# Kernel tuning notes

Measured on AMD Instinct MI355X. Metric: run time of the kernel, lower is better.

## Reference

```python
import math
import jax, jax.numpy as jnp
from jax import lax

D_MODEL = 1024
BATCH = 8
SEQ = 2048
DEPTH = 2
DEC_BATCH = 128
DEC_SEQ = 8

BRANCH_W = D_MODEL // 2
N_BRANCH = 4
HG_HEADS = 4
HG_DK = BRANCH_W // HG_HEADS
HG_DV = BRANCH_W // HG_HEADS
HG_CHUNK = 32
RW_HEAD = 64
RW_HEADS = BRANCH_W // RW_HEAD
RW_W_RANK = 64
RW_A_RANK = 64
RW_G_RANK = 128
RW_DECAY_SCALE = 0.606531
RW_GN_EPS = 64e-5
CF_WIDTH = 31
LRU_BLOCKS = 8
LRU_BW = BRANCH_W // LRU_BLOCKS
LRU_CONV = 4
LRU_C = 8.0
MLP_HIDDEN = 4 * D_MODEL
EPS = 1e-6

HG_COLS = 4 * BRANCH_W
RW_COLS = 3 * BRANCH_W + RW_W_RANK + RW_A_RANK + RW_G_RANK
CF_COLS = 2 * BRANCH_W
LRU_COLS = 2 * BRANCH_W
IN_COLS = HG_COLS + RW_COLS + CF_COLS + LRU_COLS


def rmsnorm(x, g):
    xf = x.astype(jnp.float32)
    y = xf * lax.rsqrt(jnp.mean(xf * xf, axis=-1, keepdims=True) + EPS)
    return (y * g.astype(jnp.float32)).astype(x.dtype)


def layernorm(x, g, b):
    xf = x.astype(jnp.float32)
    mu = jnp.mean(xf, axis=-1, keepdims=True)
    var = jnp.mean(jnp.square(xf - mu), axis=-1, keepdims=True)
    y = (xf - mu) * lax.rsqrt(var + 1e-5) * g.astype(jnp.float32) + b.astype(jnp.float32)
    return y.astype(x.dtype)


def causal_dwconv(buf, u, w, b):
    k = w.shape[0]
    full = jnp.concatenate([buf.astype(u.dtype), u], axis=1)
    y = lax.conv_general_dilated(full, w[:, None, :].astype(u.dtype), window_strides=(1,),
                                 padding="VALID", dimension_numbers=("NWC", "WIO", "NWC"),
                                 feature_group_count=u.shape[-1])
    return y + b.astype(u.dtype), full[:, -(k - 1):]


def hgrn2_chunked(q, k, logf, v, s0):
    bsz, t, h, _ = q.shape
    dv = v.shape[-1]
    c = math.gcd(t, HG_CHUNK)
    n = t // c

    def to_chunks(a):
        return a.reshape(bsz, n, c, h, a.shape[-1]).transpose(1, 0, 3, 2, 4)

    causal = jnp.tril(jnp.ones((c, c), dtype=bool))[:, :, None]

    def step(s, inp):
        qi, ki, fi, vi = inp
        b = jnp.cumsum(fi, axis=2)
        o_inter = jnp.einsum("bhtd,bhdv->bhtv", qi * jnp.exp(b), s)
        diff = b[:, :, :, None, :] - b[:, :, None, :, :]
        decay = jnp.exp(jnp.where(causal, diff, -jnp.inf))
        scores = jnp.sum(qi[:, :, :, None, :] * ki[:, :, None, :, :] * decay, axis=-1)
        o = o_inter + jnp.einsum("bhts,bhsv->bhtv", scores, vi)
        b_last = b[:, :, -1:, :]
        s_new = jnp.exp(b_last[:, :, 0, :])[..., None] * s + \
            jnp.einsum("bhsd,bhsv->bhdv", ki * jnp.exp(b_last - b), vi)
        return s_new, o

    s_fin, o = lax.scan(step, s0, tuple(map(to_chunks, (q, k, logf, v))))
    return o.transpose(1, 0, 3, 2, 4).reshape(bsz, t, h, dv), s_fin


def rwkv7_scan(r, w, k, v, kk, a, s0):
    def step(s, inp):
        rt, wt, kt, vt, kkt, at = inp
        sa = jnp.einsum("bhvk,bhk->bhv", s, -kkt)
        s = s * wt[:, :, None, :] + sa[..., None] * (kkt * at)[:, :, None, :] + vt[..., None] * kt[:, :, None, :]
        return s, jnp.einsum("bhvk,bhk->bhv", s, rt)

    xs = tuple(jnp.moveaxis(z, 1, 0) for z in (r, w, k, v, kk, a))
    s_fin, y = lax.scan(step, s0, xs)
    return jnp.moveaxis(y, 0, 1), s_fin


def _lin_combine(e1, e2):
    a1, b1 = e1
    a2, b2 = e2
    return a1 * a2, a2 * b1 + b2


def token_mixers(h, p, l, lb_l, s_hg, s_rw, s_shift, s_cf, s_lh, s_lc):
    bsz, t, _ = h.shape
    dt = h.dtype
    f32 = jnp.float32
    W = BRANCH_W
    proj = h @ p["w_in"][l]
    hg, rw, cf, lr = jnp.split(proj, [HG_COLS, HG_COLS + RW_COLS, HG_COLS + RW_COLS + CF_COLS], axis=-1)

    q, fz, iv, og = jnp.split(hg.astype(f32), 4, axis=-1)
    lb_l = lb_l.astype(f32)
    logf = jnp.log(lb_l + (1.0 - lb_l) * jax.nn.sigmoid(fz))
    kf = (1.0 - lb_l) * jax.nn.sigmoid(-fz)
    o, s_hg_new = hgrn2_chunked(jax.nn.silu(q).reshape(bsz, t, HG_HEADS, HG_DK),
                                kf.reshape(bsz, t, HG_HEADS, HG_DK),
                                logf.reshape(bsz, t, HG_HEADS, HG_DK),
                                iv.reshape(bsz, t, HG_HEADS, HG_DV), s_hg.astype(f32))
    o = o * lax.rsqrt(jnp.mean(o * o, axis=-1, keepdims=True) + EPS)
    y_hg = o.reshape(bsz, t, W) * p["hg_norm_g"][l] * jax.nn.silu(og)

    prev = jnp.concatenate([s_shift[:, None, :].astype(dt), rw[:, :-1]], axis=1)
    rwm = (rw + (prev - rw) * p["rw_mu"][l]).astype(f32)
    r, k, v, wd, ad, gd = jnp.split(rwm, [W, 2 * W, 3 * W, 3 * W + RW_W_RANK, 3 * W + RW_W_RANK + RW_A_RANK], axis=-1)
    log_w = -RW_DECAY_SCALE * jax.nn.sigmoid(p["rw_w0"][l] + jnp.tanh(wd) @ p["rw_w_up"][l])
    a = jax.nn.sigmoid(p["rw_a0"][l] + ad @ p["rw_a_up"][l])
    gate = jax.nn.sigmoid(gd) @ p["rw_g_up"][l]
    hr = lambda z: z.reshape(bsz, t, RW_HEADS, RW_HEAD)
    kk = hr(k * p["rw_k_k"][l])
    kk = kk / jnp.maximum(jnp.sqrt(jnp.sum(kk * kk, axis=-1, keepdims=True)), 1e-12)
    k = k * (1.0 + (a - 1.0) * p["rw_k_a"][l])
    y, s_rw_new = rwkv7_scan(hr(r), hr(jnp.exp(log_w)), hr(k), hr(v), kk, hr(a), s_rw.astype(f32))
    mu = jnp.mean(y, axis=-1, keepdims=True)
    var = jnp.mean(jnp.square(y - mu), axis=-1, keepdims=True)
    y = ((y - mu) * lax.rsqrt(var + RW_GN_EPS)).reshape(bsz, t, W) * p["rw_ln_g"][l] + p["rw_ln_b"][l]
    bonus = jnp.sum(hr(r * k * p["rw_r_k"][l]), axis=-1, keepdims=True) * hr(v)
    y_rw = (y + bonus.reshape(bsz, t, W)) * gate

    u = cf[..., :W] * jax.nn.sigmoid(cf[..., W:])
    yc, s_cf_new = causal_dwconv(s_cf, u, p["cf_dw"][l], p["cf_dw_b"][l])
    y_cf = jax.nn.silu(layernorm(yc, p["cf_ln_g"][l], p["cf_ln_b"][l]))

    xl, gl = lr[..., :W], lr[..., W:]
    xc, s_lc_new = causal_dwconv(s_lc, xl, p["lru_conv_w"][l], p["lru_conv_b"][l])
    xcf = xc.astype(f32)
    xb = xcf.reshape(bsz, t, LRU_BLOCKS, LRU_BW)
    rg = jax.nn.sigmoid(jnp.einsum("btnc,ncd->btnd", xb, p["lru_wa"][l]).reshape(bsz, t, W) + p["lru_ba"][l])
    ig = jax.nn.sigmoid(jnp.einsum("btnc,ncd->btnd", xb, p["lru_wx"][l]).reshape(bsz, t, W) + p["lru_bx"][l])
    log_a = -LRU_C * rg * jax.nn.softplus(-p["lru_lambda"][l].astype(f32))
    a_t = jnp.exp(log_a)
    b_t = jnp.sqrt(-jnp.expm1(2.0 * log_a)) * (ig * xcf)
    b_t = b_t.at[:, 0].add(a_t[:, 0] * s_lh.astype(f32))
    _, hs = lax.associative_scan(_lin_combine, (a_t, b_t), axis=1)
    y_lru = hs * jax.nn.gelu(gl.astype(f32))

    branches = jnp.stack([y_hg, y_rw, y_cf, y_lru], axis=2).astype(dt)
    bo = jnp.einsum("btkc,kcd->btkd", branches, p["w_branch"][l])
    gates = jax.nn.sigmoid((h @ p["w_gate"][l] + p["b_gate"][l]).reshape(bsz, t, N_BRANCH, D_MODEL))
    out = jnp.sum(gates * bo, axis=2) @ p["w_out"][l]
    new_states = (s_hg_new.astype(s_hg.dtype), s_rw_new.astype(s_rw.dtype), rw[:, -1].astype(s_shift.dtype),
                  s_cf_new.astype(s_cf.dtype), hs[:, -1].astype(s_lh.dtype), s_lc_new.astype(s_lc.dtype))
    return out, new_states


def trunk(x, c, states, p):
    sm = jax.nn.softmax(p["hg_lower"].astype(jnp.float32), axis=0)
    lb = jnp.cumsum(sm, axis=0) - sm[0]
    mod_c = jax.nn.silu(c)
    collected = [[] for _ in range(6)]
    for l in range(DEPTH):
        mod = mod_c @ p["ada_w"][l] + p["ada_b"][l]
        sh1, sc1, g1, sh2, sc2, g2 = [m[:, None, :] for m in jnp.split(mod, 6, axis=-1)]
        h = rmsnorm(x, p["norm_mix_g"][l]) * (1.0 + sc1) + sh1
        out, st_new = token_mixers(h, p, l, lb[l], *[s[l] for s in states])
        x = x + g1 * out
        h2 = rmsnorm(x, p["norm_mlp_g"][l]) * (1.0 + sc2) + sh2
        x = x + g2 * (jnp.square(jax.nn.relu(h2 @ p["w_mlp1"][l])) @ p["w_mlp2"][l])
        for lst, s in zip(collected, st_new):
            lst.append(s)
    y = rmsnorm(x, p["norm_final_g"])
    return y, [jnp.stack(lst, axis=0) for lst in collected]


def setup_inputs(seed: int = 0) -> dict:
    key = jax.random.key(seed)
    keys = jax.random.split(key, 64)
    ctr = [0]

    def nrm(shape, s):
        kk = keys[ctr[0]]
        ctr[0] += 1
        return s * jax.random.normal(kk, shape, jnp.float32)

    def unif(shape, lo, hi):
        kk = keys[ctr[0]]
        ctr[0] += 1
        return jax.random.uniform(kk, shape, jnp.float32, lo, hi)

    D, W, L = D_MODEL, BRANCH_W, DEPTH
    inp = {}
    inp["x_prompt"] = nrm((BATCH, SEQ, D), 1.0)
    inp["x_sample"] = nrm((DEC_BATCH, DEC_SEQ, D), 1.0)
    inp["state_hgrn"] = nrm((L, DEC_BATCH, HG_HEADS, HG_DK, HG_DV), 0.5)
    inp["state_rwkv"] = nrm((L, DEC_BATCH, RW_HEADS, RW_HEAD, RW_HEAD), 0.3)
    inp["state_rwkv_shift"] = nrm((L, DEC_BATCH, RW_COLS), 1.0)
    inp["state_conv"] = nrm((L, DEC_BATCH, CF_WIDTH - 1, W), 0.5)
    inp["state_lru_h"] = nrm((L, DEC_BATCH, W), 0.5)
    inp["state_lru_conv"] = nrm((L, DEC_BATCH, LRU_CONV - 1, W), 1.0)
    inp["c_prompt"] = nrm((BATCH, D), 1.0)
    inp["c_sample"] = nrm((DEC_BATCH, D), 1.0)
    inp["ada_w"] = nrm((L, D, 6 * D), 0.5 * D ** -0.5)
    inp["ada_b"] = nrm((L, 6 * D), 0.02)
    inp["norm_mix_g"] = 1.0 + nrm((L, D), 0.05)
    inp["norm_mlp_g"] = 1.0 + nrm((L, D), 0.05)
    inp["norm_final_g"] = 1.0 + nrm((D,), 0.05)
    inp["w_in"] = nrm((L, D, IN_COLS), D ** -0.5)
    inp["hg_lower"] = nrm((L, W), 0.1)
    inp["hg_norm_g"] = 1.0 + nrm((L, W), 0.05)
    inp["rw_mu"] = unif((L, RW_COLS), 0.0, 1.0)
    inp["rw_w0"] = nrm((L, W), 0.5)
    inp["rw_w_up"] = nrm((L, RW_W_RANK, W), 0.5 * RW_W_RANK ** -0.5)
# ... rest of the reference not shown
```

## Files before the change

kernel.hip:

```cpp
#include <hip/hip_runtime.h>
#include <hip/hip_cooperative_groups.h>
#include <cstdio>
#include <cstdint>
namespace cg = cooperative_groups;
namespace pg8 {
#define PG8_LAS __attribute__((address_space(3)))
typedef unsigned short bf16_t;
typedef short bf16x8 __attribute__((ext_vector_type(8)));
typedef float f32x4 __attribute__((ext_vector_type(4)));
typedef unsigned u32x4 __attribute__((ext_vector_type(4)));
constexpr int BM = 256, BK = 64, HALF = 128, HTB = HALF * BK * 2  , STAGE_BYTES = 8 * HTB, NXCD = 8, WGM = 8;

__host__ __device__ __forceinline__ int lds_byte(int r, int c) { const int st = (r >> 4) * 2 + (c >> 5), rr = r & 15, cc = c & 31, ob = rr * 64 + cc * 2; return st * 1024 + (ob ^ (((ob >> 9) & 1) << 5)); }
__host__ __device__ __forceinline__ void stage_rc(int b, int& R, int& C) { const int st = b / 1024, sb = b % 1024, swz = sb ^ (((sb >> 9) & 1) << 5); R = (st >> 1) * 16 + swz / 64; C = (st & 1) * 32 + (swz % 64) / 2; }
__host__ __device__ __forceinline__ int perm32(int rho) { const int n = rho >> 4, i = rho & 15; return 8 * (i >> 2) + 4 * n + (i & 3); }

struct Unit { int pm, pn; };
struct Gemm { const bf16_t* A; const bf16_t* Bt; int M, N, K; };

struct StaticOrder {
    int nM, nN, nwg, G, c;
    __host__ __device__ void init(int M, int N, int G_, int c_) { nM = M / BM; nN = N / BM; nwg = nM * nN; G = G_; c = c_; }
    __host__ __device__ bool next(int i, Unit& u) const {
        const long L = (long)i * G + c; if (L >= nwg) return false;
// ... 581 lines not shown
            { float rc[4], kc[4], vc[4], rp[4], kp[4], vp[4]; unpack4(C.rc, rc); unpack4(C.kc, kc); unpack4(C.vc, vc); unpack4(C.rp, rp); unpack4(C.kp, kp); unpack4(C.vp, vp);
              const f32x4 mr = *(const f32x4*)(mu + hc), mk = *(const f32x4*)(mu + 512 + hc), mv = *(const f32x4*)(mu + 1024 + hc);
#pragma unroll
              for (int i = 0; i < 4; ++i) { r4[i] = rc[i] + (rp[i] - rc[i]) * mr[i]; k4[i] = kc[i] + (kp[i] - kc[i]) * mk[i]; v4[i] = vc[i] + (vp[i] - vc[i]) * mv[i]; } }
            float wd[4], av[4], kkr[4]; float ssq = 0.f;
#pragma unroll
            for (int i = 0; i < 4; ++i) { wd[i] = __expf(-0.606531f * sigm(pw0[i] + lw[i])); av[i] = sigm(pa0[i] + la[i]); kkr[i] = k4[i] * pkk[i]; ssq += kkr[i] * kkr[i]; }
            ssq = red16(ssq); const float inv = 1.f / fmaxf(sqrtf(ssq), 1e-12f);
            float bon = 0.f; float k2[4], kkv[4], kav[4];
#pragma unroll
            for (int i = 0; i < 4; ++i) { kkv[i] = kkr[i] * inv; k2[i] = k4[i] * (1.f + (av[i] - 1.f) * pka[i]); kav[i] = kkv[i] * av[i]; bon += r4[i] * k2[i] * prk[i]; }
            *(LAS f32x4*)(SR + st * 64 + c4) = (f32x4){r4[0], r4[1], r4[2], r4[3]}; *(LAS f32x4*)(SW + st * 64 + c4) = (f32x4){wd[0], wd[1], wd[2], wd[3]};
            *(LAS f32x4*)(SK + st * 64 + c4) = (f32x4){k2[0], k2[1], k2[2], k2[3]}; *(LAS f32x4*)(SKK + st * 64 + c4) = (f32x4){kkv[0], kkv[1], kkv[2], kkv[3]};
            *(LAS f32x4*)(SKA + st * 64 + c4) = (f32x4){kav[0], kav[1], kav[2], kav[3]}; *(LAS f32x4*)(SV + st * 64 + c4) = (f32x4){v4[0], v4[1], v4[2], v4[3]};
            *(LAS f32x4*)(SG + st * 64 + c4) = lg;
            bon = red16(bon); if (sub == 0) SB[st] = bon;
        }
        if (t0 + 32 + st < T) rwkv_prefetch(P, PROJ, shs, smp, row0, t0 + 32 + st, sub, hc);
        LDS_BARRIER();
        if ((both || tid < 256) && !(mode & 2)) { const LAS float* b0 = SR + ks * 4; const LAS float* pv = SV + sv;
          RwVec A, B; rw_load(A, b0, pv);
          for (int t = 0; t < tc; t += 2) {
              rw_load(B, b0 + (t + 1) * 64, pv + (t + 1) * 64);
              const f32x2 ya = rw_step2(s0, s1, A);
              if (ks == 0) *(LAS f32x2*)(SY + t * 64 + sv) = ya;
              if (t + 2 < tc) rw_load(A, b0 + (t + 2) * 64, pv + (t + 2) * 64);
              const f32x2 yb = rw_step2(s0, s1, B);
              if (ks == 0) *(LAS f32x2*)(SY + (t + 1) * 64 + sv) = yb;
          } }
        RW_PF_WAIT(P);
        LDS_BARRIER();
        if (st < tc && (both || (sub >> 3) == half) && !(mode & 1)) {
            const f32x4 y4 = *(const LAS f32x4*)(SY + st * 64 + c4);
            const float sy = red8((y4[0] + y4[1]) + (y4[2] + y4[3])), sq = red8((y4[0] * y4[0] + y4[1] * y4[1]) + (y4[2] * y4[2] + y4[3] * y4[3]));
            if ((sub & 7) == 0) *(f32x2*)((float*)(a.ws + WS_RST) + (size_t)grow * 32 + h * 4 + (sub >> 3) * 2) = (f32x2){sy, sq};
            const float bon = SB[st];
            const f32x4 vv4 = *(const LAS f32x4*)(SV + st * 64 + c4), gg4 = *(const LAS f32x4*)(SG + st * 64 + c4);
            float c1[4], c2[4];
#pragma unroll
            for (int i = 0; i < 4; ++i) { c1[i] = plg[i] * gg4[i]; c2[i] = (plb[i] + bon * vv4[i]) * gg4[i]; }
            *(v2u*)(BR + (size_t)grow * 2048 + 512 + hc) = pack4(y4[0], y4[1], y4[2], y4[3]);
            bf16* GC = (bf16*)(a.ws + WS_G) + (size_t)grow * 1024;
            *(v2u*)(GC + hc) = pack4(c1[0], c1[1], c1[2], c1[3]); *(v2u*)(GC + 512 + hc) = pack4(c2[0], c2[1], c2[2], c2[3]);
        }
    }
    if ((both || tid < 256) && !(mode & 1)) { float* so = a.out + (smp ? O_RW_S : O_RW_P) + ((size_t)(l * Bg + bo) * 8 + h) * 4096 + sv * 64 + ks * 4;
      *(f32x4*)so = (f32x4){s0[0].x, s0[0].y, s0[1].x, s0[1].y}; *(f32x4*)(so + 64) = (f32x4){s1[0].x, s1[0].y, s1[1].x, s1[1].y}; }
    { float* sh = a.out + (smp ? O_SH_S : O_SH_P) + (size_t)(l * Bg + bo) * 1792; const bf16* pl = PROJ + (size_t)(row0 + T - 1) * INC + 2048;
      if ((both || half == 0) && tid < 64 && !(mode & 1)) { sh[h * 64 + tid] = bf2f(pl[h * 64 + tid]); sh[512 + h * 64 + tid] = bf2f(pl[512 + h * 64 + tid]); sh[1024 + h * 64 + tid] = bf2f(pl[1024 + h * 64 + tid]); }
      if ((both || half == 0) && h == 0 && tid >= 256 && !(mode & 1)) sh[1536 + tid - 256] = bf2f(pl[1536 + tid - 256]); }
    __syncthreads();
}

struct LrPre { v2u x0, x1, x2, x3, g; };
#define LR_PF_WAIT(P) asm volatile("s_waitcnt vmcnt(0)" : "+v"(P.x0), "+v"(P.x1), "+v"(P.x2), "+v"(P.x3), "+v"(P.g) :: "memory")
__device__ __forceinline__ void lru_prefetch(LrPre& P, const bf16* PROJ, const float* cst, bool smp, int row0, int tg, int ch) {
    const bf16* p = PROJ + (size_t)(row0 + tg) * INC + 4864 + ch;
    P.g = gload8(p + 512); P.x3 = gload8(p);
    if (tg >= 3) { P.x2 = gload8(p - INC); P.x1 = gload8(p - 2 * INC); P.x0 = gload8(p - 3 * INC); }
    else {
        v2u* dst[3] = {&P.x2, &P.x1, &P.x0};
#pragma unroll
        for (int j = 0; j < 3; ++j) { const int ts = tg - 1 - j;
            if (ts >= 0) *dst[j] = gload8(p - (j + 1) * INC);
            else if (smp) { const float* q = cst + (3 + ts) * 512 + ch; *dst[j] = pack4(q[0], q[1], q[2], q[3]); }
            else *dst[j] = (v2u){0u, 0u}; } }
}
__device__ __forceinline__ void lru_unit(LAS unsigned char* lds, const MArgs& a, int tid_in, int l, int seq, int n) {
    SEQ_SETUP
    const int tid = tid_in, lane = tid & 63, wave = __builtin_amdgcn_readfirstlane(tid >> 6);
    const bf16* PROJ = (const bf16*)(a.ws + WS_BIG); bf16* BR = (bf16*)(a.ws + WS_BR);
    LAS bf16* WAT = (LAS bf16*)lds; LAS bf16* WXT = WAT + 64 * 72; LAS bf16* XCB = WXT + 64 * 72;
    LAS float* RA = (LAS float*)(lds + 23040); LAS float* RI = RA + 2048; LAS float* AA = RI + 2048; LAS float* BB = AA + 2048; LAS float* HS = BB + 2048;
    const int st = tid >> 4, sub = tid & 15, d4 = sub * 4, ch = n * 64 + d4;
    const float* cst = INP(I_SLC) + (size_t)(l * 128 + (smp ? bs : 0)) * 3 * 512;
    LrPre P; P.x0 = (v2u){0u, 0u}; P.x1 = P.x0; P.x2 = P.x0; P.x3 = P.x0; P.g = P.x0;
    if (st < T) lru_prefetch(P, PROJ, cst, smp, row0, st, ch);
    LR_PF_WAIT(P);
    { const int c = tid >> 3, d8 = (tid & 7) * 8;
      const float* p = INP(I_LWA) + (size_t)(l * 8 + n) * 4096 + c * 64 + d8; f32x4 x0 = *(const f32x4*)p, x1 = *(const f32x4*)(p + 4);
#pragma unroll
      for (int i = 0; i < 4; ++i) { WAT[(d8 + i) * 72 + c] = (bf16)(cvt_pk_bf16(x0[i], 0.f) & 0xffffu); WAT[(d8 + 4 + i) * 72 + c] = (bf16)(cvt_pk_bf16(x1[i], 0.f) & 0xffffu); }
      p = INP(I_LWX) + (size_t)(l * 8 + n) * 4096 + c * 64 + d8; x0 = *(const f32x4*)p; x1 = *(const f32x4*)(p + 4);
#pragma unroll
      for (int i = 0; i < 4; ++i) { WXT[(d8 + i) * 72 + c] = (bf16)(cvt_pk_bf16(x0[i], 0.f) & 0xffffu); WXT[(d8 + 4 + i) * 72 + c] = (bf16)(cvt_pk_bf16(x1[i], 0.f) & 0xffffu); } }
    float hprev = (smp && wave == 0) ? INP(I_SLH)[(size_t)(l * 128 + bs) * 512 + n * 64 + lane] : 0.f;
    float cw[4][4], cb[4], ba[4], bx[4], sp[4];
#pragma unroll
    for (int i = 0; i < 4; ++i) {
#pragma unroll
        for (int j = 0; j < 4; ++j) cw[j][i] = INP(I_LCW)[(l * 4 + j) * 512 + ch + i];
        cb[i] = INP(I_LCB)[l * 512 + ch + i]; ba[i] = INP(I_LBA)[l * 512 + ch + i]; bx[i] = INP(I_LBX)[l * 512 + ch + i];
        const float lam = INP(I_LAM)[l * 512 + ch + i]; sp[i] = log1pf(__expf(-lam)); }
    VM_DRAIN_KNOWN();
    for (int t0 = 0; t0 < T; t0 += 32) {
        const int tc = (T - t0) < 32 ? (T - t0) : 32;
        const int grow = row0 + t0 + st;
        const LrPre C = P;
        float xc[4], gl[4];
        if (st < tc) { float x0[4], x1[4], x2[4], x3[4]; unpack4(C.x0, x0); unpack4(C.x1, x1); unpack4(C.x2, x2); unpack4(C.x3, x3); unpack4(C.g, gl);
#pragma unroll
            for (int i = 0; i < 4; ++i) xc[i] = cb[i] + cw[0][i] * x0[i] + cw[1][i] * x1[i] + cw[2][i] * x2[i] + cw[3][i] * x3[i];
            *(LAS v2u*)(XCB + st * 72 + d4) = pack4(xc[0], xc[1], xc[2], xc[3]); }
        LDS_BARRIER();
        { const int mt = wave >> 2, nq = wave & 3, fr = lane & 15, fq = lane >> 4;
          if (mt * 16 < tc) {
// ... 62 lines not shown
    const float bias = INP(I_CFDWB)[l * 512 + c];
    __syncthreads();
    { float acc[TC];
#pragma unroll
      for (int t = 0; t < TC; ++t) acc[t] = bias;
#pragma unroll
      for (int i = 0; i < NR; ++i) { const float u = U[i * 512 + c];
#pragma unroll
          for (int t = 0; t < TC; ++t) { if (i - t >= 0 && i - t <= 30) acc[t] += u * w[i - t]; } }
#pragma unroll
      for (int t = 0; t < TC; ++t) { if (t < tc) U[t * 512 + c] = acc[t]; } }
    if (t0 + tc == T) { float* so = a.out + (smp ? O_CV_S : O_CV_P) + (size_t)(l * Bg + bo) * 30 * 512 + c;
#pragma unroll 6
        for (int i = 0; i < 30; ++i) so[i * 512] = U[(tc + i) * 512 + c]; }
    __syncthreads();
    for (int t = wave; t < tc; t += 8) {
        const f32x4 x0 = *(const LAS f32x4*)(U + t * 512 + lane * 8), x1 = *(const LAS f32x4*)(U + t * 512 + lane * 8 + 4);
        const float mean = wave_sum((x0[0] + x0[1]) + (x0[2] + x0[3]) + (x1[0] + x1[1]) + (x1[2] + x1[3])) * (1.f / 512.f);
        float d[8] = {x0[0] - mean, x0[1] - mean, x0[2] - mean, x0[3] - mean, x1[0] - mean, x1[1] - mean, x1[2] - mean, x1[3] - mean};
        float q = 0.f;
#pragma unroll
        for (int j = 0; j < 8; ++j) q += d[j] * d[j];
        const float rstd = rsqrtf(wave_sum(q) * (1.f / 512.f) + 1e-5f);
        const float* g = INP(I_CFLG) + l * 512 + lane * 8; const float* b = INP(I_CFLB) + l * 512 + lane * 8;
#pragma unroll
        for (int j = 0; j < 8; ++j) d[j] = silu_(d[j] * rstd * g[j] + b[j]);
        *(v4u*)(BR + (size_t)(row0 + t0 + t) * 2048 + 1024 + lane * 8) = pack8(d);
    }
    __syncthreads();
}

__device__ __forceinline__ void phase_mixers(const Args& a, int l, LAS unsigned char* lds, int rep = 0, int ulo = 0, int uhi = 3968, int mode = 0) {
    unsigned* ctr = (unsigned*)(a.ws + WS_CTL) + 64 * (1 + l + 2 * rep);
    volatile LAS unsigned* slot = (volatile LAS unsigned*)(lds + MISC_OFF);
    for (;;) {
        if (threadIdx.x == 0) slot[0] = atomicAdd(ctr, 1u);
        __syncthreads();
        const int u = (int)slot[0] + ulo;
        __syncthreads();
        if (u >= uhi) break;
        int kind, seq, p1, p2 = 0;
        if (u < 128) { kind = 0; seq = u >> 4; p1 = (u >> 1) & 7; p2 = u & 1; }
        else if (u < 192) { const int v = u - 128; kind = 1; seq = v >> 3; p1 = (v >> 1) & 3; p2 = v & 1; }
        else if (u < 256) { const int v = u - 192; kind = 2; seq = v >> 3; p1 = v & 7; }
        else if (u < 768) { const int v = u - 256; kind = 3; seq = v >> 6; p1 = (v & 63) * 32; p2 = 32; }
        else if (u < 1792) { const int v = u - 768; kind = 1; seq = 8 + (v >> 3); p1 = (v >> 1) & 3; p2 = v & 1; }
        else if (u < 2816) { const int v = u - 1792; kind = 0; seq = 8 + (v >> 3); p1 = v & 7; p2 = 0; }
        else if (u < 3840) { const int v = u - 2816; kind = 2; seq = 8 + (v >> 3); p1 = v & 7; }
        else { const int v = u - 3840; kind = 3; seq = 8 + v; p1 = 0; p2 = 8; }
        MArgs m; m.out = a.out; m.ws = a.ws; int ll = l;
        int tl = threadIdx.x;
        int md = mode;
        asm volatile("" : "+s"(m.out), "+s"(m.ws), "+s"(ll), "+v"(tl), "+s"(md));
        if (kind == 0) rwkv_unit(lds, m, tl, ll, seq, p1, p2, md);
        else if (kind == 1) hg_unit(lds, m, tl, ll, seq, p1, p2, md);
        else if (kind == 2) lru_unit(lds, m, tl, ll, seq, p1);
        else cf_unit<32>(lds, m, tl, ll, seq, p1, p2);
    }
}

#define XB_TMO      128
#define XB_XCNT(j)  (256  + 64 * (j))
#define XB_XSUB(j)  (1280 + 64 * (j))
#define XB_XGEN(j)  (2304 + 64 * (j))
#define XB_TOP      3328
#define XB_TOPGEN   3392
#define XCD_BAR_WORDS 3456
#define XB_SPIN_CAP (1u << 18)

__device__ __forceinline__ unsigned xb_ld(unsigned* p)              { return __hip_atomic_load(p, __ATOMIC_RELAXED, __HIP_MEMORY_SCOPE_AGENT); }
__device__ __forceinline__ unsigned xb_add(unsigned* p, unsigned v) { return __hip_atomic_fetch_add(p, v, __ATOMIC_RELAXED, __HIP_MEMORY_SCOPE_AGENT); }
__device__ __forceinline__ unsigned xb_xcc_id() { return (unsigned)__builtin_amdgcn_s_getreg((3 << 11) | 20) & 0xFu; }
#define XB_SPIN(cond, bar) do { unsigned _sp = 0; while (cond) { __builtin_amdgcn_s_sleep(1); \
    if ((++_sp & 255u) == 0u) { if (xb_ld(&(bar)[XB_TMO])) break; if (_sp > XB_SPIN_CAP) { atomicAdd(&(bar)[XB_TMO], 1u); break; } } } } while (0)

struct XcdBarrier {
    unsigned* bar; unsigned x;
    volatile LAS unsigned* st;
};

__device__ __forceinline__ XcdBarrier xcd_barrier_post(unsigned* bar, volatile LAS unsigned* st) {
    XcdBarrier b; b.bar = bar; b.x = xb_xcc_id(); b.st = st;
    if (threadIdx.x == 0) (void)xb_add(&bar[XB_XCNT(b.x)], 1u);
    return b;
}
__device__ __forceinline__ void xcd_barrier_complete(unsigned* bar, unsigned x, unsigned& nloc, unsigned& nx) {
    const unsigned G = gridDim.x * gridDim.y * gridDim.z;
    unsigned sum, cnt, mine, sp = 0u;
    for (;;) {
        sum = 0u; cnt = 0u; mine = 0u;
#pragma unroll
        for (unsigned j = 0; j < 16; ++j) { const unsigned c = xb_ld(&bar[XB_XCNT(j)]); sum += c; cnt += (c > 0u) ? 1u : 0u; mine = (j == x) ? c : mine; }
        if (sum == G) break;
        __builtin_amdgcn_s_sleep(1);
        if ((++sp & 255u) == 0u) { if (xb_ld(&bar[XB_TMO])) break; if (sp > XB_SPIN_CAP) { atomicAdd(&bar[XB_TMO], 1u); break; } }
    }
    nloc = mine > 0u ? mine : 1u; nx = cnt > 0u ? cnt : 1u;
}

__device__ __forceinline__ void xcd_barrier(const XcdBarrier& b) {
    asm volatile("s_waitcnt vmcnt(0)" ::: "memory");
    __syncthreads();
    if (threadIdx.x == 0) {
        unsigned* bar = b.bar;
        __builtin_amdgcn_s_waitcnt(0);
        unsigned nloc = b.st[0], nx = b.st[1];
        if (nloc == 0u) { xcd_barrier_complete(bar, b.x, nloc, nx); b.st[0] = nloc; b.st[1] = nx; }
        const unsigned old = xb_add(&bar[XB_XSUB(b.x)], 1u);
        const unsigned gen = old / nloc;
        if (old + 1u == (gen + 1u) * nloc) {
            __builtin_amdgcn_fence(__ATOMIC_RELEASE, "agent");
            asm volatile("s_waitcnt vmcnt(0)" ::: "memory");
            const unsigned og = xb_add(&bar[XB_TOP], 1u);
            const unsigned tg = og / nx;
            if (og + 1u == (tg + 1u) * nx) xb_add(&bar[XB_TOPGEN], 1u);
            else XB_SPIN(xb_ld(&bar[XB_TOPGEN]) == tg, bar);
            __builtin_amdgcn_fence(__ATOMIC_ACQUIRE, "agent");
            xb_add(&bar[XB_XGEN(b.x)], 1u);
            asm volatile("s_waitcnt vmcnt(0)" ::: "memory");
        } else {
            XB_SPIN(xb_ld(&bar[XB_XGEN(b.x)]) == gen, bar);
            __builtin_amdgcn_fence(__ATOMIC_ACQUIRE, "agent");
            asm volatile("s_waitcnt vmcnt(0)" ::: "memory");
        }
    }
    __syncthreads();
}

constexpr int N_PHASES = 21;
#define IN(k) (a.ph_lo <= (k) && (k) < a.ph_hi)
#define SEAM(k) do { if (IN(k) && IN((k) + 1)) { if (a.ph_hi == 0x7fffffff) cg::this_grid().sync(); xcd_barrier(xbar); } } while (0)
template <int l> __device__ __forceinline__ void layer_phases(const Args& a, LAS unsigned char* lds, int G, int gw, int NGW, int wave, int lane, const XcdBarrier& xbar) {
    constexpr int P = 2 + 9 * l;
    const bf16* H = (const bf16*)(a.ws + WS_H);
    const float* MODL = (const float*)(a.ws + WS_MOD) + l * 6144;
    const bool fuse13 = G == 256 && IN(P + 0) && IN(P + 1) && IN(P + 3) && IN(P + 4);
    if (IN(P + 0)) { if (l == 1 && !fuse13) phase_conv_layer(a, 1, lds, gw, NGW, wave, lane, G > 80 ? 6528 : 0, 10624); phase_norm(a, l, 0, gw, NGW, lane); }
    SEAM(P + 0);
    if (IN(P + 1)) {
        pg8::Gemm g{H, (const pg8::bf16_t*)(a.ws + WS_WIN), NTOK, INC, 1024}; pg8::StaticOrder S; S.init(NTOK, INC, G, (int)blockIdx.x);
        pg8::EpiProj E{(pg8::bf16_t*)(a.ws + WS_BIG), INP(I_HGL), l};
        pg8::gemm_phase<pg8::EpiProj, pg8::StaticOrder, true, true>(lds, g, S, E);
        if (fuse13 && (int)blockIdx.x >= 28 && (int)blockIdx.x < 92) {
            pg8::Gemm g2{H + (size_t)NPR * 1024, (const pg8::bf16_t*)(a.ws + WS_WG), NTOK - NPR, 4096, 1024}; pg8::StaticOrder S2; S2.init(NTOK - NPR, 4096, 64, (int)blockIdx.x - 28);
            pg8::EpiGate E2{(pg8::bf16_t*)(a.ws + WS_GS), INP(I_BGATE) + l * 4096};
            pg8::gemm_phase<pg8::EpiGate, pg8::StaticOrder, true, true>(lds, g2, S2, E2);
        }
        if (fuse13 && (int)blockIdx.x >= 92)
            phase_conv_layer(a, l, lds, ((int)blockIdx.x - 92) * 8 + wave, (G - 92) * 8, wave, lane, l == 0 ? 4992 : 6528, 10624);
    }
    SEAM(P + 1);
#ifdef PROBE_MIX
    if (IN(P + 2)) { phase_mixers(a, l, lds); xcd_barrier(xbar); phase_mixers(a, l, lds, 1, PROBE_LO, PROBE_HI, PROBE_MODE); }
#else
    if (IN(P + 2)) phase_mixers(a, l, lds);
#endif
    SEAM(P + 2);
    if (IN(P + 3)) {
        phase_hg_post(a, gw, NGW, lane);
        const int Mg = fuse13 ? NPR : NTOK;
        pg8::Gemm g{H, (const pg8::bf16_t*)(a.ws + WS_WG), Mg, 4096, 1024}; pg8::StaticOrder S; S.init(Mg, 4096, G, (int)blockIdx.x);
        pg8::EpiGate E{(pg8::bf16_t*)(a.ws + WS_BIG), INP(I_BGATE) + l * 4096};
        pg8::gemm_phase<pg8::EpiGate, pg8::StaticOrder, true, true>(lds, g, S, E);
    }
    SEAM(P + 3);
    if (IN(P + 4)) {
        pg8::Gemm g{(const pg8::bf16_t*)(a.ws + WS_BR), (const pg8::bf16_t*)(a.ws + WS_WB), NTOK, 1024, 2048}; pg8::StaticOrder S; S.init(NTOK, 1024, G, (int)blockIdx.x);
        pg8::EpiBranch E{(pg8::bf16_t*)(a.ws + WS_G), (const pg8::bf16_t*)(a.ws + WS_BIG), fuse13 ? (const pg8::bf16_t*)(a.ws + WS_GS) - (size_t)NPR * 4096 : (const pg8::bf16_t*)(a.ws + WS_BIG)};
        pg8::gemm_phase<pg8::EpiBranch, pg8::StaticOrder, true, true>(lds, g, S, E);
    }
    SEAM(P + 4);
    if (IN(P + 5)) {
        pg8::Gemm g{(const pg8::bf16_t*)(a.ws + WS_G), (const pg8::bf16_t*)(a.ws + WS_WO), NTOK, 1024, 1024}; pg8::StaticOrder S; S.init(NTOK, 1024, G, (int)blockIdx.x);
        pg8::EpiRes E{a.out, l == 0 ? INP(I_XP) : a.out, l == 0 ? INP(I_XS) : a.out + (size_t)NPR * 1024, MODL + 2048, 0};
        pg8::gemm_phase<pg8::EpiRes, pg8::StaticOrder, true, true>(lds, g, S, E);
    }
    SEAM(P + 5);
    const bool fuse67 = G > 64 && IN(P + 6) && IN(P + 7) && IN(P + 8);
    if (IN(P + 6)) {
        if (fuse67) {
            phase_norm(a, l, 1, gw, NGW, lane, NPR, NTOK);
            xcd_barrier(xbar);
            if ((int)blockIdx.x < 64) {
                pg8::Gemm g{H + (size_t)NPR * 1024, (const pg8::bf16_t*)(a.ws + WS_W1), NTOK - NPR, 4096, 1024}; pg8::StaticOrder S; S.init(NTOK - NPR, 4096, 64, (int)blockIdx.x);
                pg8::EpiRelu2 E{(pg8::bf16_t*)(a.ws + WS_BIG) + (size_t)NPR * 4096};
                pg8::gemm_phase<pg8::EpiRelu2, pg8::StaticOrder, true, true>(lds, g, S, E);
            } else phase_norm(a, l, 1, ((int)blockIdx.x - 64) * 8 + wave, (G - 64) * 8, lane, 0, NPR);
        } else phase_norm(a, l, 1, gw, NGW, lane);
    }
    SEAM(P + 6);
    if (IN(P + 7)) {
        const pg8::bf16_t* W1 = (const pg8::bf16_t*)(a.ws + WS_W1); pg8::bf16_t* U = (pg8::bf16_t*)(a.ws + WS_BIG);
        if (G > 16 && IN(P + 8)) {
            if (!fuse67) {
              { pg8::Gemm g{H + (size_t)NPR * 1024, W1, NTOK - NPR, 4096, 1024}; pg8::StaticOrder S; S.init(NTOK - NPR, 4096, G, (int)blockIdx.x);
                pg8::EpiRelu2 E{U + (size_t)NPR * 4096};
                pg8::gemm_phase<pg8::EpiRelu2, pg8::StaticOrder, true, true>(lds, g, S, E); }
              xcd_barrier(xbar);
            }
            if ((int)blockIdx.x < 16) {
                pg8::Gemm g{U + (size_t)NPR * 4096, (const pg8::bf16_t*)(a.ws + WS_W2), NTOK - NPR, 1024, 4096}; pg8::StaticOrder S; S.init(NTOK - NPR, 1024, 16, (int)blockIdx.x);
                pg8::EpiRes E{a.out, a.out, a.out + (size_t)NPR * 1024, MODL + 5120, NPR};
                pg8::gemm_phase<pg8::EpiRes, pg8::StaticOrder, true, true>(lds, g, S, E);
            } else {
                pg8::Gemm g{H, W1, NPR, 4096, 1024}; pg8::StaticOrder S; S.init(NPR, 4096, G - 16, (int)blockIdx.x - 16);
                pg8::EpiRelu2 E{U};
                pg8::gemm_phase<pg8::EpiRelu2, pg8::StaticOrder, true, true>(lds, g, S, E);
                if (l == 0 && (int)blockIdx.x >= 80 && G > 80)
                    phase_conv_layer(a, 1, lds, ((int)blockIdx.x - 80) * 8 + wave, (G - 80) * 8, wave, lane, 0, 6528);
            }
        } else {
            pg8::Gemm g{H, W1, NTOK, 4096, 1024}; pg8::StaticOrder S; S.init(NTOK, 4096, G, (int)blockIdx.x);
            pg8::EpiRelu2 E{U};
            pg8::gemm_phase<pg8::EpiRelu2, pg8::StaticOrder, true, true>(lds, g, S, E);
        }
    }
    SEAM(P + 7);
    if (IN(P + 8)) {
        const int Mrows = (G > 16 && IN(P + 7)) ? NPR : NTOK;
        pg8::Gemm g{(const pg8::bf16_t*)(a.ws + WS_BIG), (const pg8::bf16_t*)(a.ws + WS_W2), Mrows, 1024, 4096}; pg8::StaticOrder S; S.init(Mrows, 1024, G, (int)blockIdx.x);
        pg8::EpiRes E{a.out, a.out, a.out + (size_t)NPR * 1024, MODL + 5120, 0};
        pg8::gemm_phase<pg8::EpiRes, pg8::StaticOrder, true, true>(lds, g, S, E);
    }
    SEAM(P + 8);
}
__global__ void __launch_bounds__(512, 2) mega(Args a) {
    LAS unsigned char* lds = (LAS unsigned char*)lds_raw;
    const int tid = threadIdx.x, lane = tid & 63, wave = __builtin_amdgcn_readfirstlane(tid >> 6);
    const int G = gridDim.x, gw = blockIdx.x * 8 + wave, NGW = G * 8;
    if (tid == 0) {
#pragma unroll
        for (int i = 0; i < 46; ++i) *(LAS unsigned long long*)(lds + TAB_OFF + 8 * i) = (unsigned long long)a.in[i];
        *(LAS unsigned*)(lds + MISC_OFF + 32) = 0u; *(LAS unsigned*)(lds + MISC_OFF + 36) = 0u;
    }
    __syncthreads();
    XcdBarrier xbar; xbar.bar = (unsigned*)(a.ws + WS_CTL) + 4096; xbar.x = 0; xbar.st = (volatile LAS unsigned*)(lds + MISC_OFF + 32);
    if (a.ph_hi - a.ph_lo > 1) xbar = xcd_barrier_post((unsigned*)(a.ws + WS_CTL) + 4096, (volatile LAS unsigned*)(lds + MISC_OFF + 32));
    if (IN(0)) phase_conv_ada(a, lds, gw, NGW, wave, lane);
    SEAM(0);
    if (IN(1)) {
        pg8::Gemm g{(const pg8::bf16_t*)(a.ws + WS_CA), (const pg8::bf16_t*)(a.ws + WS_BIG), 256, 12288, 1024}; pg8::StaticOrder S; S.init(256, 12288, G, (int)blockIdx.x);
        pg8::EpiMod E{(float*)(a.ws + WS_MOD), INP(I_ADAB)};
        pg8::gemm_phase<pg8::EpiMod, pg8::StaticOrder, true, true>(lds, g, S, E);
        if ((int)blockIdx.x >= 48 && G > 48)
            phase_conv_layer(a, 0, lds, ((int)blockIdx.x - 48) * 8 + wave, (G - 48) * 8, wave, lane, 0, (G == 256 && a.ph_lo == 0 && a.ph_hi == N_PHASES) ? 4992 : 10624);
        else if (G <= 48) phase_conv_layer(a, 0, lds, gw, NGW, wave, lane, 0, 10624);
    }
    SEAM(1);
    layer_phases<0>(a, lds, G, gw, NGW, wave, lane, xbar);
    layer_phases<1>(a, lds, G, gw, NGW, wave, lane, xbar);
#ifdef PROBE_SYNC
    for (int i = 0; i < 40; ++i) xcd_barrier(xbar);
#endif
    if (IN(20)) phase_final(a, gw, NGW, lane);
}

extern "C" void kernel_launch(void* const* d_in, const int* in_sizes, int n_in, void* d_out, int out_size, void* d_ws, size_t ws_size, hipStream_t stream) {
    static int grid = 0;
    if (grid == 0) {
        if (n_in != 46 || ws_size < WS_END) { fprintf(stderr, "kernel_launch: bad n_in %d or ws %zu (< %zu)\n", n_in, ws_size, (size_t)WS_END); grid = -1; return; }
        (void)hipFuncSetAttribute((const void*)mega, hipFuncAttributeMaxDynamicSharedMemorySize, LDS_BYTES);
        int dev = 0, cus = 0, per_cu = 0;
        (void)hipGetDevice(&dev); (void)hipDeviceGetAttribute(&cus, hipDeviceAttributeMultiprocessorCount, dev);
        (void)hipOccupancyMaxActiveBlocksPerMultiprocessor(&per_cu, (const void*)mega, 512, LDS_BYTES);
        if (per_cu < 1) fprintf(stderr, "kernel_launch: occupancy query says %d\n", per_cu);
        (void)hipGetLastError();
        grid = cus > 0 ? cus : 256;
    }
    if (grid < 0) return;
    (void)hipMemsetAsync((char*)d_ws + WS_CTL, 0, CTL_BYTES, stream);
    Args a{};
    for (int i = 0; i < 46; ++i) a.in[i] = (const float*)d_in[i];
    a.out = (float*)d_out; a.ws = (unsigned char*)d_ws;
#if MK_SINGLE
    a.ph_lo = 0; a.ph_hi = N_PHASES;
    void* args[] = {&a};
    hipError_t e = hipLaunchCooperativeKernel((const void*)mega, dim3(grid), dim3(512), args, LDS_BYTES, stream);
    if (e != hipSuccess) fprintf(stderr, "cooperative launch failed: %s (grid %d)\n", hipGetErrorString(e), grid);
#else
    for (int ph = 0; ph < N_PHASES; ++ph) { a.ph_lo = ph; a.ph_hi = ph + 1; hipLaunchKernelGGL(mega, dim3(grid), dim3(512), LDS_BYTES, stream, a); }
#endif
}
```

Before: 3.541 ms.

## Add producer-consumer RWKV prompt unit and drop conv overlap in GEMM phase

Adds a specialised RWKV-7 unit for the prompt sequences. Four waves act as producers: they do the token-shift mixing, the low-rank w/a/g projections on MFMA and the decay and key preprocessing for the next 16-token chunk. The other four waves run the state scan on the current chunk from a double-buffered LDS area, which is meant to hide the preprocessing latency behind the recurrence. The change also removes the conv work that was overlapped inside the input-projection GEMM phase and moves it back to the norm phase. That simplifies scheduling but may lose that earlier overlap.

New measurement: 3.418 ms. 3.5% less time.

```diff
diff --git a/kernel.hip b/kernel.hip
--- a/kernel.hip
+++ b/kernel.hip
@@ -657,6 +657,147 @@
     __syncthreads();
 }
 
+__device__ __forceinline__ void rw_load16(RwVec& X, const LAS float* b, const LAS float* pv) {
+    X.r = *(const LAS f32x4*)b; X.w = *(const LAS f32x4*)(b + 1024); X.k = *(const LAS f32x4*)(b + 2048); X.q = *(const LAS f32x4*)(b + 3072); X.e = *(const LAS f32x4*)(b + 4096); X.vv = *(const LAS f32x2*)pv;
+}
+#define RW_SCAN16(TLO, THI) do { const LAS float* b0_ = Sc + ks * 4; const LAS float* pv_ = Sc + 5120 + sv; LAS float* sy_ = SY + (c & 1) * 1024 + sv; \
+        RwVec A_, B_; rw_load16(A_, b0_ + (TLO) * 64, pv_ + (TLO) * 64); \
+        for (int t = (TLO); t < (THI); t += 2) { rw_load16(B_, b0_ + (t + 1) * 64, pv_ + (t + 1) * 64); \
+            const f32x2 ya_ = rw_step2(s0, s1, A_); if (ks == 0) *(LAS f32x2*)(sy_ + t * 64) = ya_; \
+            if (t + 2 < (THI)) rw_load16(A_, b0_ + (t + 2) * 64, pv_ + (t + 2) * 64); \
+            const f32x2 yb_ = rw_step2(s0, s1, B_); if (ks == 0) *(LAS f32x2*)(sy_ + (t + 1) * 64) = yb_; } } while (0)
+__device__ __forceinline__ void rwkv_unit_pc(LAS unsigned char* lds, const MArgs& a, int tid_in, int l, int seq, int h, int half) {
+    constexpr int T = 2048, NC = T / 16;
+    const int row0 = seq * 2048;
+    const int tid = tid_in, lane = tid & 63, wave = __builtin_amdgcn_readfirstlane(tid >> 6);
+    const bool prod = wave >= 4;
+    const bf16* PROJ = (const bf16*)(a.ws + WS_BIG); bf16* BR = (bf16*)(a.ws + WS_BR);
+    LAS float* SS = (LAS float*)lds;
+    LAS float* SY = (LAS float*)(lds + 57344);
+    LAS float* SB = (LAS float*)(lds + 65536);
+    LAS bf16* WUPT = (LAS bf16*)(lds + 65664); LAS bf16* AUPT = WUPT + 64 * 72; LAS bf16* GUPT = AUPT + 64 * 72;
+    LAS bf16* LRB = (LAS bf16*)(lds + 101504);
+    LAS float* LWA = (LAS float*)(lds + 109952);
+    const int st = (tid & 255) >> 4, sub = tid & 15, c4 = sub * 4, hc = h * 64 + c4;
+    const float* mu = INP(I_MU) + l * 1792;
+    RwPre P;
+    P.lc0 = (v4u){0u, 0u, 0u, 0u}; P.lc1 = P.lc0; P.lp0 = P.lc0; P.lp1 = P.lc0; P.rc = (v2u){0u, 0u}; P.kc = P.rc; P.vc = P.rc; P.rp = P.rc; P.kp = P.rc; P.vp = P.rc;
+    if (prod) { rwkv_prefetch(P, PROJ, mu, false, row0, st, sub, hc); RW_PF_WAIT(P); }
+    { const int j = tid >> 3, c8 = (tid & 7) * 8;
+      const float* p = INP(I_WUP) + ((size_t)l * 64 + j) * 512 + h * 64 + c8; f32x4 x0 = *(const f32x4*)p, x1 = *(const f32x4*)(p + 4);
+#pragma unroll
+      for (int i = 0; i < 4; ++i) { WUPT[(c8 + i) * 72 + j] = (bf16)(cvt_pk_bf16(x0[i], 0.f) & 0xffffu); WUPT[(c8 + 4 + i) * 72 + j] = (bf16)(cvt_pk_bf16(x1[i], 0.f) & 0xffffu); }
+      p = INP(I_AUP) + ((size_t)l * 64 + j) * 512 + h * 64 + c8; x0 = *(const f32x4*)p; x1 = *(const f32x4*)(p + 4);
+#pragma unroll
+      for (int i = 0; i < 4; ++i) { AUPT[(c8 + i) * 72 + j] = (bf16)(cvt_pk_bf16(x0[i], 0.f) & 0xffffu); AUPT[(c8 + 4 + i) * 72 + j] = (bf16)(cvt_pk_bf16(x1[i], 0.f) & 0xffffu); }
+#pragma unroll
+      for (int r = 0; r < 2; ++r) { const int jj = j + 64 * r; p = INP(I_GUP) + ((size_t)l * 128 + jj) * 512 + h * 64 + c8; x0 = *(const f32x4*)p; x1 = *(const f32x4*)(p + 4);
+#pragma unroll
+          for (int i = 0; i < 4; ++i) { GUPT[(c8 + i) * 136 + jj] = (bf16)(cvt_pk_bf16(x0[i], 0.f) & 0xffffu); GUPT[(c8 + 4 + i) * 136 + jj] = (bf16)(cvt_pk_bf16(x1[i], 0.f) & 0xffffu); } } }
+    const int sv = half * 32 + ((tid >> 4) & 15) * 2, ks = tid & 15;
+    f32x2 s0[2], s1[2];
+    s0[0] = (f32x2){0.f, 0.f}; s0[1] = s0[0]; s1[0] = s0[0]; s1[1] = s0[0];
+    const f32x4 pw0 = *(const f32x4*)(INP(I_W0) + l * 512 + hc), pa0 = *(const f32x4*)(INP(I_A0) + l * 512 + hc), pkk = *(const f32x4*)(INP(I_KK) + l * 512 + hc), pka = *(const f32x4*)(INP(I_KA) + l * 512 + hc);
+    const f32x4 prk = *(const f32x4*)(INP(I_RK) + l * 512 + hc), plg = *(const f32x4*)(INP(I_LNG) + l * 512 + hc), plb = *(const f32x4*)(INP(I_LNB) + l * 512 + hc);
+    const f32x4 mr = *(const f32x4*)(mu + hc), mk = *(const f32x4*)(mu + 512 + hc), mv = *(const f32x4*)(mu + 1024 + hc);
+    f32x4 ml[4];
+#pragma unroll
+    for (int i = 0; i < 4; ++i) ml[i] = *(const f32x4*)(mu + 1536 + sub * 16 + 4 * i);
+    VM_DRAIN_KNOWN();
+    LDS_BARRIER();
+    for (int c = -1; c < NC; ++c) {
+        const int pc = c + 1;
+        LAS float* Sp = SS + (pc & 1) * 7168; const LAS float* Sc = SS + (c & 1) * 7168;
+        const RwPre C = P;
+        if (prod) {
+            if (pc < NC) { const int j0 = sub * 16;
+#pragma unroll
+                for (int hh = 0; hh < 2; ++hh) { float xc[8], xp[8]; unpack8(hh ? C.lc1 : C.lc0, xc); unpack8(hh ? C.lp1 : C.lp0, xp);
+                    float o[8];
+#pragma unroll
+                    for (int i = 0; i < 8; ++i) { const float m_ = ml[2 * hh + (i >> 2)][i & 3]; float x = xc[i] + (xp[i] - xc[i]) * m_; o[i] = j0 < 64 ? tanh_(x) : (j0 < 128 ? x : sigm(x)); }
+                    *(LAS v4u*)(LRB + st * 264 + j0 + 8 * hh) = pack8(o); } }
+        } else {
+            if (c >= 1 && (sub >> 3) == half) {
+                const int cc = c - 1, grow = row0 + cc * 16 + st; const LAS float* Sq = SS + (cc & 1) * 7168;
+                const f32x4 y4 = *(const LAS f32x4*)(SY + (cc & 1) * 1024 + st * 64 + c4);
+                const float sy = red8((y4[0] + y4[1]) + (y4[2] + y4[3])), sq = red8((y4[0] * y4[0] + y4[1] * y4[1]) + (y4[2] * y4[2] + y4[3] * y4[3]));
+                if ((sub & 7) == 0) *(f32x2*)((float*)(a.ws + WS_RST) + (size_t)grow * 32 + h * 4 + half * 2) = (f32x2){sy, sq};
+                const float bon = SB[(cc & 1) * 16 + st];
+                const f32x4 vv4 = *(const LAS f32x4*)(Sq + 5120 + st * 64 + c4), gg4 = *(const LAS f32x4*)(Sq + 6144 + st * 64 + c4);
+                float c1[4], c2[4];
+#pragma unroll
+                for (int i = 0; i < 4; ++i) { c1[i] = plg[i] * gg4[i]; c2[i] = (plb[i] + bon * vv4[i]) * gg4[i]; }
+                *(v2u*)(BR + (size_t)grow * 2048 + 512 + hc) = pack4(y4[0], y4[1], y4[2], y4[3]);
+                bf16* GC = (bf16*)(a.ws + WS_G) + (size_t)grow * 1024;
+                *(v2u*)(GC + hc) = pack4(c1[0], c1[1], c1[2], c1[3]); *(v2u*)(GC + 512 + hc) = pack4(c2[0], c2[1], c2[2], c2[3]);
+            }
+            if (c >= 0) RW_SCAN16(0, 6);
+        }
+        LDS_BARRIER();
+        if (prod) {
+            if (pc < NC) { const int nt = wave - 4, fr = lane & 15, fq = lane >> 4;
+                f32x4 cw = {0.f, 0.f, 0.f, 0.f}, ca = {0.f, 0.f, 0.f, 0.f}, cgt = {0.f, 0.f, 0.f, 0.f};
+                const LAS bf16* ar = LRB + fr * 264 + fq * 8;
+#pragma unroll
+                for (int kk = 0; kk < 2; ++kk) {
+                    cw = __builtin_amdgcn_mfma_f32_16x16x32_bf16(*(const LAS pg8::bf16x8*)(ar + kk * 32), *(const LAS pg8::bf16x8*)(WUPT + (nt * 16 + fr) * 72 + kk * 32 + fq * 8), cw, 0, 0, 0);
+                    ca = __builtin_amdgcn_mfma_f32_16x16x32_bf16(*(const LAS pg8::bf16x8*)(ar + 64 + kk * 32), *(const LAS pg8::bf16x8*)(AUPT + (nt * 16 + fr) * 72 + kk * 32 + fq * 8), ca, 0, 0, 0); }
+#pragma unroll
+                for (int kk = 0; kk < 4; ++kk)
+                    cgt = __builtin_amdgcn_mfma_f32_16x16x32_bf16(*(const LAS pg8::bf16x8*)(ar + 128 + kk * 32), *(const LAS pg8::bf16x8*)(GUPT + (nt * 16 + fr) * 136 + kk * 32 + fq * 8), cgt, 0, 0, 0);
+#pragma unroll
+                for (int j = 0; j < 4; ++j) { const int o = (fq * 4 + j) * 64 + nt * 16 + fr; LWA[o] = cw[j]; LWA[1024 + o] = ca[j]; LWA[2048 + o] = cgt[j]; } }
+        } else if (c >= 0) RW_SCAN16(6, 12);
+        LDS_BARRIER();
+        if (prod) {
+            if (pc < NC) {
+                const f32x4 lw = *(const LAS f32x4*)(LWA + st * 64 + c4), la = *(const LAS f32x4*)(LWA + 1024 + st * 64 + c4), lg = *(const LAS f32x4*)(LWA + 2048 + st * 64 + c4);
+                float r4[4], k4[4], v4[4];
+                { float rc[4], kc[4], vc[4], rp[4], kp[4], vp[4]; unpack4(C.rc, rc); unpack4(C.kc, kc); unpack4(C.vc, vc); unpack4(C.rp, rp); unpack4(C.kp, kp); unpack4(C.vp, vp);
+#pragma unroll
+                  for (int i = 0; i < 4; ++i) { r4[i] = rc[i] + (rp[i] - rc[i]) * mr[i]; k4[i] = kc[i] + (kp[i] - kc[i]) * mk[i]; v4[i] = vc[i] + (vp[i] - vc[i]) * mv[i]; } }
+                float wd[4], av[4], kkr[4]; float ssq = 0.f;
+#pragma unroll
+                for (int i = 0; i < 4; ++i) { wd[i] = __expf(-0.606531f * sigm(pw0[i] + lw[i])); av[i] = sigm(pa0[i] + la[i]); kkr[i] = k4[i] * pkk[i]; ssq += kkr[i] * kkr[i]; }
+                ssq = red16(ssq); const float inv = 1.f / fmaxf(sqrtf(ssq), 1e-12f);
+                float bon = 0.f; float k2[4], kkv[4], kav[4];
+#pragma unroll
+                for (int i = 0; i < 4; ++i) { kkv[i] = kkr[i] * inv; k2[i] = k4[i] * (1.f + (av[i] - 1.f) * pka[i]); kav[i] = kkv[i] * av[i]; bon += r4[i] * k2[i] * prk[i]; }
+                LAS float* d = Sp + st * 64 + c4;
+                *(LAS f32x4*)d = (f32x4){r4[0], r4[1], r4[2], r4[3]}; *(LAS f32x4*)(d + 1024) = (f32x4){wd[0], wd[1], wd[2], wd[3]};
+                *(LAS f32x4*)(d + 2048) = (f32x4){k2[0], k2[1], k2[2], k2[3]}; *(LAS f32x4*)(d + 3072) = (f32x4){kkv[0], kkv[1], kkv[2], kkv[3]};
+                *(LAS f32x4*)(d + 4096) = (f32x4){kav[0], kav[1], kav[2], kav[3]}; *(LAS f32x4*)(d + 5120) = (f32x4){v4[0], v4[1], v4[2], v4[3]};
+                *(LAS f32x4*)(d + 6144) = lg;
+                bon = red16(bon); if (sub == 0) SB[(pc & 1) * 16 + st] = bon;
+            }
+            if (pc + 1 < NC) rwkv_prefetch(P, PROJ, mu, false, row0, (pc + 1) * 16 + st, sub, hc);
+            RW_PF_WAIT(P);
+        } else if (c >= 0) RW_SCAN16(12, 16);
+        LDS_BARRIER();
+    }
+    if (!prod && (sub >> 3) == half) {
+        const int cc = NC - 1, grow = row0 + cc * 16 + st; const LAS float* Sq = SS + (cc & 1) * 7168;
+        const f32x4 y4 = *(const LAS f32x4*)(SY + (cc & 1) * 1024 + st * 64 + c4);
+        const float sy = red8((y4[0] + y4[1]) + (y4[2] + y4[3])), sq = red8((y4[0] * y4[0] + y4[1] * y4[1]) + (y4[2] * y4[2] + y4[3] * y4[3]));
+        if ((sub & 7) == 0) *(f32x2*)((float*)(a.ws + WS_RST) + (size_t)grow * 32 + h * 4 + half * 2) = (f32x2){sy, sq};
+        const float bon = SB[(cc & 1) * 16 + st];
+        const f32x4 vv4 = *(const LAS f32x4*)(Sq + 5120 + st * 64 + c4), gg4 = *(const LAS f32x4*)(Sq + 6144 + st * 64 + c4);
+        float c1[4], c2[4];
+#pragma unroll
+        for (int i = 0; i < 4; ++i) { c1[i] = plg[i] * gg4[i]; c2[i] = (plb[i] + bon * vv4[i]) * gg4[i]; }
+        *(v2u*)(BR + (size_t)grow * 2048 + 512 + hc) = pack4(y4[0], y4[1], y4[2], y4[3]);
+        bf16* GC = (bf16*)(a.ws + WS_G) + (size_t)grow * 1024;
+        *(v2u*)(GC + hc) = pack4(c1[0], c1[1], c1[2], c1[3]); *(v2u*)(GC + 512 + hc) = pack4(c2[0], c2[1], c2[2], c2[3]);
+    }
+    if (!prod) { float* so = a.out + O_RW_P + ((size_t)(l * 8 + seq) * 8 + h) * 4096 + sv * 64 + ks * 4;
+      *(f32x4*)so = (f32x4){s0[0].x, s0[0].y, s0[1].x, s0[1].y}; *(f32x4*)(so + 64) = (f32x4){s1[0].x, s1[0].y, s1[1].x, s1[1].y}; }
+    { float* sh = a.out + O_SH_P + (size_t)(l * 8 + seq) * 1792; const bf16* pl = PROJ + (size_t)(row0 + T - 1) * INC + 2048;
+      if (half == 0 && tid < 64) { sh[h * 64 + tid] = bf2f(pl[h * 64 + tid]); sh[512 + h * 64 + tid] = bf2f(pl[512 + h * 64 + tid]); sh[1024 + h * 64 + tid] = bf2f(pl[1024 + h * 64 + tid]); }
+      if (half == 0 && h == 0 && tid >= 256) sh[1536 + tid - 256] = bf2f(pl[1536 + tid - 256]); }
+    __syncthreads();
+}
+
 struct LrPre { v2u x0, x1, x2, x3, g; };
 #define LR_PF_WAIT(P) asm volatile("s_waitcnt vmcnt(0)" : "+v"(P.x0), "+v"(P.x1), "+v"(P.x2), "+v"(P.x3), "+v"(P.g) :: "memory")
 __device__ __forceinline__ void lru_prefetch(LrPre& P, const bf16* PROJ, const float* cst, bool smp, int row0, int tg, int ch) {
@@ -825,7 +966,7 @@
         int tl = threadIdx.x;
         int md = mode;
         asm volatile("" : "+s"(m.out), "+s"(m.ws), "+s"(ll), "+v"(tl), "+s"(md));
-        if (kind == 0) rwkv_unit(lds, m, tl, ll, seq, p1, p2, md);
+        if (kind == 0) { if (seq < 8) rwkv_unit_pc(lds, m, tl, ll, seq, p1, p2); else rwkv_unit(lds, m, tl, ll, seq, p1, p2, md); }
         else if (kind == 1) hg_unit(lds, m, tl, ll, seq, p1, p2, md);
         else if (kind == 2) lru_unit(lds, m, tl, ll, seq, p1);
         else cf_unit<32>(lds, m, tl, ll, seq, p1, p2);
@@ -907,9 +1048,9 @@
     constexpr int P = 2 + 9 * l;
     const bf16* H = (const bf16*)(a.ws + WS_H);
     const float* MODL = (const float*)(a.ws + WS_MOD) + l * 6144;
-    const bool fuse13 = G == 256 && IN(P + 0) && IN(P + 1) && IN(P + 3) && IN(P + 4);
-    if (IN(P + 0)) { if (l == 1 && !fuse13) phase_conv_layer(a, 1, lds, gw, NGW, wave, lane, G > 80 ? 6528 : 0, 10624); phase_norm(a, l, 0, gw, NGW, lane); }
+    if (IN(P + 0)) { if (l == 1) phase_conv_layer(a, 1, lds, gw, NGW, wave, lane, G > 80 ? 6528 : 0, 10624); phase_norm(a, l, 0, gw, NGW, lane); }
     SEAM(P + 0);
+    const bool fuse13 = G == 256 && IN(P + 1) && IN(P + 3) && IN(P + 4);
     if (IN(P + 1)) {
         pg8::Gemm g{H, (const pg8::bf16_t*)(a.ws + WS_WIN), NTOK, INC, 1024}; pg8::StaticOrder S; S.init(NTOK, INC, G, (int)blockIdx.x);
         pg8::EpiProj E{(pg8::bf16_t*)(a.ws + WS_BIG), INP(I_HGL), l};
@@ -919,8 +1060,6 @@
             pg8::EpiGate E2{(pg8::bf16_t*)(a.ws + WS_GS), INP(I_BGATE) + l * 4096};
             pg8::gemm_phase<pg8::EpiGate, pg8::StaticOrder, true, true>(lds, g2, S2, E2);
         }
-        if (fuse13 && (int)blockIdx.x >= 92)
-            phase_conv_layer(a, l, lds, ((int)blockIdx.x - 92) * 8 + wave, (G - 92) * 8, wave, lane, l == 0 ? 4992 : 6528, 10624);
     }
     SEAM(P + 1);
 #ifdef PROBE_MIX
@@ -1016,7 +1155,7 @@
         pg8::EpiMod E{(float*)(a.ws + WS_MOD), INP(I_ADAB)};
         pg8::gemm_phase<pg8::EpiMod, pg8::StaticOrder, true, true>(lds, g, S, E);
         if ((int)blockIdx.x >= 48 && G > 48)
-            phase_conv_layer(a, 0, lds, ((int)blockIdx.x - 48) * 8 + wave, (G - 48) * 8, wave, lane, 0, (G == 256 && a.ph_lo == 0 && a.ph_hi == N_PHASES) ? 4992 : 10624);
+            phase_conv_layer(a, 0, lds, ((int)blockIdx.x - 48) * 8 + wave, (G - 48) * 8, wave, lane, 0, 10624);
         else if (G <= 48) phase_conv_layer(a, 0, lds, gw, NGW, wave, lane, 0, 10624);
     }
     SEAM(1);
```
